# Optimization experiments

Hardware: AMD Instinct MI355X
Metric: run time of the kernel (lower is better)

Reference implementation:

```python
import jax, jax.numpy as jnp
from jax import lax


D_MODEL = 1024
BATCH = 16
SEQ = 2048
DEPTH = 4
DEC_BATCH = 8
DEC_SEQ = 2048

HEAD_DIM = 64
HGRN_WIDTH = (3 * D_MODEL) // 8
HGRN_HEADS = HGRN_WIDTH // HEAD_DIM
RWKV_WIDTH = (3 * D_MODEL) // 8
RWKV_HEADS = RWKV_WIDTH // HEAD_DIM
CONV_WIDTH = D_MODEL - HGRN_WIDTH - RWKV_WIDTH
DECAY_LORA = 32
ICLR_LORA = 32
GATE_LORA = 64
CONV_KERNEL = 31
CONV_PAD = (CONV_KERNEL - 1) // 2
FFN_HIDDEN = 4 * D_MODEL
CHUNK = 32
LN_EPS = 1e-5
RMS_EPS = 1e-6
GN_EPS = 64e-5
DN_ALPHA = (2 * DEPTH) ** 0.25
DN_BETA = (8 * DEPTH) ** -0.25

N_HGRN_COLS = 5 * HGRN_WIDTH
N_RWKV_COLS = 3 * RWKV_WIDTH + 2 * DECAY_LORA + 2 * ICLR_LORA + GATE_LORA
N_CONV_COLS = 2 * CONV_WIDTH
N_IN = N_HGRN_COLS + N_RWKV_COLS + N_CONV_COLS
IN_SPLITS = (N_HGRN_COLS, N_HGRN_COLS + N_RWKV_COLS)
RWKV_SPLITS = (RWKV_WIDTH, 2 * RWKV_WIDTH, 3 * RWKV_WIDTH,
               3 * RWKV_WIDTH + 2 * DECAY_LORA,
               3 * RWKV_WIDTH + 2 * DECAY_LORA + 2 * ICLR_LORA)


def _layer_norm(x, g, b, eps=LN_EPS):
    xf = x.astype(jnp.float32)
    mu = jnp.mean(xf, -1, keepdims=True)
    var = jnp.mean(jnp.square(xf - mu), -1, keepdims=True)
    return ((xf - mu) * lax.rsqrt(var + eps) * g.astype(jnp.float32) + b.astype(jnp.float32)).astype(x.dtype)


def _fwd_bwd(t2):
    return jnp.stack([t2[0], jnp.flip(t2[1], axis=1)])


def _hgrn2_chunkwise(q, log_f, k, v):
    *lead, L, K = q.shape
    V = v.shape[-1]
    n = L // CHUNK
    def blk(t):
        return t.reshape(*lead, n, CHUNK, t.shape[-1])
    q, log_f, k, v = blk(q), blk(log_f), blk(k), blk(v)
    lam = jnp.cumsum(log_f, axis=-2)
    lam_end = lam[..., -1:, :]
    q_dec = q * jnp.exp(lam)
    k_inv = k * jnp.exp(-lam)
    k_end = k * jnp.exp(lam_end - lam)
    upto_t = jnp.tril(jnp.ones((CHUNK, CHUNK), dtype=bool))
    scores = jnp.where(upto_t, jnp.einsum('...tk,...sk->...ts', q_dec, k_inv), 0.0)
    o_intra = jnp.einsum('...ts,...sv->...tv', scores, v)
    d_state = jnp.einsum('...sk,...sv->...kv', k_end, v)
    block_decay = jnp.exp(lam_end[..., 0, :])

    def step(S, inp):
        dec, dS = inp
        return dec[..., None] * S + dS, S

    s0 = jnp.zeros((*lead, K, V), jnp.float32)
    _, s_in = lax.scan(step, s0, (jnp.moveaxis(block_decay, -2, 0), jnp.moveaxis(d_state, -3, 0)))
    s_in = jnp.moveaxis(s_in, 0, -3)
    o_inter = jnp.einsum('...tk,...kv->...tv', q_dec, s_in)
    return (o_intra + o_inter).reshape(*lead, L, V)


def _hgrn2_mixer(cols, lb, norm_g):
    B, L, _ = cols.shape
    q, f_fw, f_bw, inp, g = jnp.split(cols.astype(jnp.float32), 5, axis=-1)
    lb = lb.astype(jnp.float32)[:, None, None, :]
    f = lb + (1.0 - lb) * jax.nn.sigmoid(jnp.stack([f_fw, f_bw]))

    def heads(t2):
        t2 = _fwd_bwd(t2)
        return t2.reshape(2, B, L, HGRN_HEADS, HEAD_DIM).transpose(0, 1, 3, 2, 4)

    o = _hgrn2_chunkwise(heads(jnp.stack([q, q])), heads(jnp.log(f)), heads(1.0 - f),
                         heads(jnp.stack([inp, inp])))
    o = o[0] + jnp.flip(o[1], axis=2)
    o = o.transpose(0, 2, 1, 3)
    o = o * lax.rsqrt(jnp.mean(jnp.square(o), -1, keepdims=True) + RMS_EPS) \
        * norm_g.astype(jnp.float32).reshape(HGRN_HEADS, HEAD_DIM)
    return o.reshape(B, L, HGRN_WIDTH) * jax.nn.silu(g)


def _rwkv7_step(S, inp):
    r, decay, k, v, kk, a = inp
    sa = jnp.einsum('dbhvk,dbhk->dbhv', S, -kk)
    S = S * decay[..., None, :] + sa[..., None] * (kk * a)[..., None, :] + v[..., None] * k[..., None, :]
    o = jnp.einsum('dbhvk,dbhk->dbhv', S, r)
    return S, o


def _rwkv7_mixer(cols, shift_mu, w0, w_up, a0, a_up, g_up, k_k, k_a, r_k, gn_g, gn_b):
    B, L, _ = cols.shape
    H, K, W = RWKV_HEADS, HEAD_DIM, RWKV_WIDTH
    u = cols.astype(jnp.float32)
    u_prev = jnp.pad(u[:, :-1], ((0, 0), (1, 0), (0, 0)))
    u_next = jnp.pad(u[:, 1:], ((0, 0), (0, 1), (0, 0)))
    u = u + shift_mu[0] * (u_prev - u) + shift_mu[1] * (u_next - u)
    r, k, v, wd, ad, gd = jnp.split(u, list(RWKV_SPLITS), axis=-1)
    wd = jnp.tanh(wd).reshape(B, L, 2, DECAY_LORA)
    ad = ad.reshape(B, L, 2, ICLR_LORA)
    w = -jax.nn.softplus(-(w0[:, None, None, :] + jnp.einsum('bldr,drc->dblc', wd, w_up))) - 0.5
    decay = jnp.exp(-jnp.exp(w.astype(jnp.float32)))
    a = jax.nn.sigmoid((a0[:, None, None, :] + jnp.einsum('bldr,drc->dblc', ad, a_up)).astype(jnp.float32))
    g = jnp.einsum('blr,rc->blc', jax.nn.sigmoid(gd), g_up).astype(jnp.float32)
    kk = (k * k_k).reshape(B, L, H, K)
    kk = (kk / jnp.maximum(jnp.linalg.norm(kk, axis=-1, keepdims=True), 1e-12)).reshape(B, L, W)
    k_dir = (k * (1.0 + (a - 1.0) * k_a)).astype(jnp.float32)

    def seq(t2):
        t2 = _fwd_bwd(t2.astype(jnp.float32))
        return jnp.moveaxis(t2.reshape(2, B, L, H, K), 2, 0)

    def shared(t):
        return seq(jnp.stack([t, t]))

    s0 = jnp.zeros((2, B, H, K, K), jnp.float32)
    _, o = lax.scan(_rwkv7_step, s0, (shared(r), seq(decay), seq(k_dir), shared(v), shared(kk), seq(a)))
    o = jnp.moveaxis(o, 0, 2)
    o = o[0] + jnp.flip(o[1], axis=1)
    mu_o = jnp.mean(o, -1, keepdims=True)
    var_o = jnp.mean(jnp.square(o - mu_o), -1, keepdims=True)
    o = (o - mu_o) * lax.rsqrt(var_o + GN_EPS) * gn_g.reshape(H, K) + gn_b.reshape(H, K)
    rh = r.reshape(B, L, H, K)
    kh = (0.5 * (k_dir[0] + k_dir[1])).reshape(B, L, H, K)
    vh = v.reshape(B, L, H, K)
    bonus = jnp.sum(rh * kh * r_k, -1, keepdims=True) * vh
    return ((o + bonus).reshape(B, L, W) * g).astype(jnp.float32)


def _conv_mixer(cols, conv_w, conv_b, ln_g, ln_b):
    val, gate = jnp.split(cols, 2, axis=-1)
    z = val * jax.nn.sigmoid(gate)
    z = lax.conv_general_dilated(z, conv_w[:, None, :], window_strides=(1,),
                                 padding=[(CONV_PAD, CONV_PAD)],
                                 dimension_numbers=('NWC', 'WIO', 'NWC'),
                                 feature_group_count=CONV_WIDTH) + conv_b
    return jax.nn.silu(_layer_norm(z, ln_g, ln_b))


def _encode(x, ln_in_g, ln_in_b, hgrn_lb_logits, w_in, hgrn_norm_g, rwkv_shift_mu, rwkv_w0,
            rwkv_w_up, rwkv_a0, rwkv_a_up, rwkv_g_up, rwkv_k_k, rwkv_k_a, rwkv_r_k, rwkv_gn_g,
            rwkv_gn_b, conv_w, conv_b, conv_ln_g, conv_ln_b, w_out, ln1_g, ln1_b, w_ffn_up,
            w_ffn_down, ln2_g, ln2_b):
    x = _layer_norm(x, ln_in_g, ln_in_b)
    lb_all = jnp.cumsum(jax.nn.softmax(hgrn_lb_logits.astype(jnp.float32), axis=1), axis=1)[:, :DEPTH]
    for l in range(DEPTH):
        proj = jnp.einsum('bld,dn->bln', x, w_in[l])
        h_cols, r_cols, c_cols = jnp.split(proj, list(IN_SPLITS), axis=-1)
        y_h = _hgrn2_mixer(h_cols, lb_all[:, l], hgrn_norm_g[l]).astype(x.dtype)
        y_r = _rwkv7_mixer(r_cols, rwkv_shift_mu[l], rwkv_w0[l], rwkv_w_up[l], rwkv_a0[l],
                           rwkv_a_up[l], rwkv_g_up[l], rwkv_k_k[l], rwkv_k_a[l], rwkv_r_k[l],
                           rwkv_gn_g[l], rwkv_gn_b[l]).astype(x.dtype)
        y_c = _conv_mixer(c_cols, conv_w[l], conv_b[l], conv_ln_g[l], conv_ln_b[l]).astype(x.dtype)
        mix = jnp.concatenate([y_h, y_r, y_c], axis=-1)
        x = _layer_norm(DN_ALPHA * x + jnp.einsum('bld,de->ble', mix, w_out[l]), ln1_g[l], ln1_b[l])
        hid = jnp.square(jax.nn.relu(jnp.einsum('bld,df->blf', x, w_ffn_up[l])))
        x = _layer_norm(DN_ALPHA * x + jnp.einsum('blf,fd->bld', hid, w_ffn_down[l]), ln2_g[l], ln2_b[l])
    return x


def setup_inputs(seed: int = 0) -> dict:
    key = jax.random.key(seed)
    ks = jax.random.split(key, 32)
    f32 = jnp.float32
    D, W, R, C = D_MODEL, HGRN_WIDTH, RWKV_WIDTH, CONV_WIDTH

    def nrm(k, shape, scale):
        return scale * jax.random.normal(k, shape, f32)

    return {
        'x_prompt': nrm(ks[0], (BATCH, SEQ, D), 1.0),
        'x_sample': nrm(ks[1], (DEC_BATCH, DEC_SEQ, D), 1.0),
        'ln_in_g': 1.0 + nrm(ks[2], (D,), 0.02),
        'ln_in_b': nrm(ks[3], (D,), 0.02),
        'hgrn_lb_logits': nrm(ks[4], (2, DEPTH + 1, W), 0.1),
        'w_in': nrm(ks[5], (DEPTH, D, N_IN), D ** -0.5),
        'hgrn_norm_g': 1.0 + nrm(ks[6], (DEPTH, W), 0.02),
        'rwkv_shift_mu': jax.random.uniform(ks[7], (DEPTH, 2, N_RWKV_COLS), f32, 0.0, 0.5),
        'rwkv_w0': jax.random.uniform(ks[8], (DEPTH, 2, R), f32, -3.0, 1.0),
        'rwkv_w_up': nrm(ks[9], (DEPTH, 2, DECAY_LORA, R), 0.1 * DECAY_LORA ** -0.5),
        'rwkv_a0': nrm(ks[10], (DEPTH, 2, R), 0.5),
        'rwkv_a_up': nrm(ks[11], (DEPTH, 2, ICLR_LORA, R), 0.1 * ICLR_LORA ** -0.5),
        'rwkv_g_up': nrm(ks[12], (DEPTH, GATE_LORA, R), GATE_LORA ** -0.5),
        'rwkv_k_k': 0.85 + nrm(ks[13], (DEPTH, R), 0.05),
        'rwkv_k_a': 1.0 + nrm(ks[14], (DEPTH, R), 0.05),
        'rwkv_r_k': nrm(ks[15], (DEPTH, RWKV_HEADS, HEAD_DIM), 0.1),
        'rwkv_gn_g': 1.0 + nrm(ks[16], (DEPTH, R), 0.02),
        'rwkv_gn_b': nrm(ks[17], (DEPTH, R), 0.02),
        'conv_w': nrm(ks[18], (DEPTH, CONV_KERNEL, C), CONV_KERNEL ** -0.5),
        'conv_b': nrm(ks[19], (DEPTH, C), 0.02),
        'conv_ln_g': 1.0 + nrm(ks[20], (DEPTH, C), 0.02),
        'conv_ln_b': nrm(ks[21], (DEPTH, C), 0.02),
        'w_out': nrm(ks[22], (DEPTH, D, D), DN_BETA * D ** -0.5),
        'ln1_g': 1.0 + nrm(ks[23], (DEPTH, D), 0.02),
        'ln1_b': nrm(ks[24], (DEPTH, D), 0.02),
        'w_ffn_up': nrm(ks[25], (DEPTH, D, FFN_HIDDEN), DN_BETA * D ** -0.5),
        'w_ffn_down': nrm(ks[26], (DEPTH, FFN_HIDDEN, D), DN_BETA * FFN_HIDDEN ** -0.5),
        'ln2_g': 1.0 + nrm(ks[27], (DEPTH, D), 0.02),
        'ln2_b': nrm(ks[28], (DEPTH, D), 0.02),
    }


def reference(x_prompt, x_sample, ln_in_g, ln_in_b, hgrn_lb_logits, w_in, hgrn_norm_g, rwkv_shift_mu,
              rwkv_w0, rwkv_w_up, rwkv_a0, rwkv_a_up, rwkv_g_up, rwkv_k_k, rwkv_k_a, rwkv_r_k,
              rwkv_gn_g, rwkv_gn_b, conv_w, conv_b, conv_ln_g, conv_ln_b, w_out, ln1_g, ln1_b,
# ... rest of the reference not shown
```

## Files before the change

### kernel.hip

```cpp
#include <hip/hip_runtime.h>
#include <hip/hip_cooperative_groups.h>
#include <cstdio>
#include <cstdint>
namespace cg = cooperative_groups;

#define LAS __attribute__((address_space(3)))
typedef unsigned short bf16_t;
typedef short bf16x8 __attribute__((ext_vector_type(8)));
typedef float f32x4 __attribute__((ext_vector_type(4)));
typedef unsigned u32x4 __attribute__((ext_vector_type(4)));
typedef unsigned u32x2 __attribute__((ext_vector_type(2)));

constexpr int D = 1024, SEQL = 2048, NSEQ = 24, MROWS = NSEQ * SEQL, DEPTH = 4, FFN = 4096;
constexpr int NIN = 3776, NINP = 3840, PS = 4096;
constexpr int RW = 384, NRW = 1344;
constexpr int P_YC = 0, P_Q = 256, P_I = 640, P_FF = 1024, P_FB = 1408, P_G = 1792;
constexpr int P_RW = 2176, P_R = P_RW, P_K = P_RW + 384, P_V = P_RW + 768, P_WD = P_RW + 1152, P_AD = P_RW + 1216, P_GD = P_RW + 1280;
constexpr int P_CV = 3520, P_CG = 3776;
constexpr float LN_EPS = 1e-5f, RMS_EPS = 1e-6f, GN_EPS = 64e-5f;
constexpr float DN_ALPHA = 1.681792830507429f;

constexpr size_t OFF_WIN = 0, SZ_WIN = (size_t)NINP * D * 2;
constexpr size_t OFF_WOUT = OFF_WIN + SZ_WIN, SZ_WOUT = (size_t)D * D * 2;
constexpr size_t OFF_WUP = OFF_WOUT + SZ_WOUT, SZ_WUP = (size_t)FFN * D * 2;
// ... 336 lines not shown

constexpr int RTC = 32;
#define RW_ISSUE(BUF, bk, bv, vvn) do { \
    DSR128(BUF[0], bk, 0); DSR128(BUF[1], bk, 16); DSR128(BUF[2], bk, 32); DSR128(BUF[3], bk, 48); \
    DSR128(BUF[4], bk, 256); DSR128(BUF[5], bk, 272); DSR128(BUF[6], bk, 288); DSR128(BUF[7], bk, 304); \
    DSR128(BUF[8], bk, 512); DSR128(BUF[9], bk, 528); DSR128(BUF[10], bk, 544); DSR128(BUF[11], bk, 560); \
    DSR128(BUF[12], bk, 768); DSR128(BUF[13], bk, 784); DSR128(BUF[14], bk, 800); DSR128(BUF[15], bk, 816); \
    DSR32(vvn, bv, 1024); } while (0)
#define RW_COMPUTE(BUF) do { \
    f32x4 sacc = S4[0] * BUF[0] + S4[1] * BUF[1]; sacc += S4[2] * BUF[2] + S4[3] * BUF[3]; \
    const float sa = xsum16(xsum32((sacc.x + sacc.y) + (sacc.z + sacc.w))); \
    f32x4 oacc = (f32x4){0.f, 0.f, 0.f, 0.f}; \
    _Pragma("unroll") for (int i_ = 0; i_ < 4; ++i_) { f32x4 sv = S4[i_] + (sa * BUF[4 + i_] + vv * BUF[8 + i_]); S4[i_] = sv; oacc += sv * BUF[12 + i_]; } \
    oval = xsum16(xsum32((oacc.x + oacc.y) + (oacc.z + oacc.w))); } while (0)

__device__ __forceinline__ void rwkv_scan_wg(const Params& p, int l, int pairIdx, LAS unsigned char* lds) {
    const int tid = opaque_tid(), wave = tid >> 6, lane = tid & 63;
    const int b = pairIdx / 6, h = pairIdx % 6;
    LAS float* ring = (LAS float*)lds;
    LAS float* lam = (LAS float*)(lds + 81920);
    const int dir = wave >> 2, rq = wave & 3;
    const int c = h * 64 + lane;
    const bf16_t* proj = (const bf16_t*)(p.ws + OFF_PROJ);
    bf16_t* o_r = (bf16_t*)(p.ws + OFF_T);
    constexpr int NCH = SEQL / RTC;
    const int kp = lane >> 4, row = lane & 15, v0 = rq * 16 + row;
    f32x4 S4[4];
#pragma unroll
    for (int k = 0; k < 4; ++k) S4[k] = (f32x4){0.f, 0.f, 0.f, 0.f};
    f32x4 A[16], B[16]; float vv = 0.f, vvn = 0.f, oval = 0.f;
    const unsigned ring_addr = (unsigned)(unsigned long long)ring + (unsigned)(dir * RTC * 1280);
    const unsigned lam_addr = (unsigned)(unsigned long long)lam + (unsigned)(dir * 4 * 256) + kp * 64;
    const unsigned offk = ring_addr + kp * 64, offv = ring_addr + v0 * 4;
    bf16_t* orow = o_r + ((size_t)dir * MROWS + (size_t)b * SEQL) * RW + h * 64 + v0;
    const float w0c = p.in[8][(l * 2 + dir) * RW + c], a0c = p.in[10][(l * 2 + dir) * RW + c];
    const float kkc = p.in[13][l * RW + c], kac = p.in[14][l * RW + c];
    const float* mu0 = p.in[7] + (size_t)(l * 2 + 0) * NRW; const float* mu1 = mu0 + NRW;
    const float mr0 = mu0[c], mr1 = mu1[c], mk0 = mu0[384 + c], mk1 = mu1[384 + c], mv0 = mu0[768 + c], mv1 = mu1[768 + c];
    const int lcol = lane < 32 ? 1152 + dir * 32 + lane : 1216 + dir * 32 + (lane - 32);
    const float ml0 = mu0[lcol], ml1 = mu1[lcol];
    bf16x8 Bw[4], Ba[4];
    {   const float* wu = p.in[9] + (size_t)((l * 2 + dir) * 32) * RW + h * 64 + (lane & 15); const float* au = p.in[11] + (size_t)((l * 2 + dir) * 32) * RW + h * 64 + (lane & 15);
#pragma unroll
        for (int ct = 0; ct < 4; ++ct)
#pragma unroll
            for (int jj = 0; jj < 8; ++jj) { const int r = (lane >> 4) * 8 + jj;
                Bw[ct][jj] = (short)f2bf(wu[(size_t)r * RW + ct * 16]); Ba[ct][jj] = (short)f2bf(au[(size_t)r * RW + ct * 16]); } }
#define RW_PREFETCH(CH) do { const int s0_ = (CH) * RTC + rq * 8; const int tlo_ = dir ? SEQL - 8 - s0_ : s0_; \
    _Pragma("unroll") for (int q = 0; q < 10; ++q) { int tr = tlo_ - 1 + q; tr = tr < 0 ? 0 : (tr >= SEQL ? SEQL - 1 : tr); \
        const bf16_t* pr = proj + ((size_t)b * SEQL + tr) * PS; \
        asm volatile("global_load_ushort %0, %1, off" : "+v"(pfd) : "v"(pr + P_R + c)); asm volatile("global_load_ushort %0, %1, off" : "+v"(pfd) : "v"(pr + P_K + c)); \
        asm volatile("global_load_ushort %0, %1, off" : "+v"(pfd) : "v"(pr + P_V + c)); asm volatile("global_load_ushort %0, %1, off" : "+v"(pfd) : "v"(pr + P_RW + lcol)); } } while (0)
    unsigned pfd = 0u;
    for (int chunk = 0; chunk < NCH; ++chunk) {
        {
            const int s0 = chunk * RTC + rq * 8;
            const int tlo = dir ? SEQL - 8 - s0 : s0;
            float rr[10], rk_[10], rv[10], rl[10];
#pragma unroll
            for (int q = 0; q < 10; ++q) {
                const int tr = tlo - 1 + q; const bool ok = (tr >= 0) && (tr < SEQL);
                const bf16_t* pr = proj + ((size_t)b * SEQL + (ok ? tr : 0)) * PS; const float m = ok ? 1.f : 0.f;
                rr[q] = m * bf2f(pr[P_R + c]); rk_[q] = m * bf2f(pr[P_K + c]); rv[q] = m * bf2f(pr[P_V + c]); rl[q] = m * bf2f(pr[P_RW + lcol]);
            }
            float rs[8], ks[8], vs[8], lo[8];
#pragma unroll
            for (int i = 0; i < 8; ++i) {
                const float rc = dir ? rr[8 - i] : rr[i + 1], rp = dir ? rr[7 - i] : rr[i], rn = dir ? rr[9 - i] : rr[i + 2];
                const float kc = dir ? rk_[8 - i] : rk_[i + 1], kp_ = dir ? rk_[7 - i] : rk_[i], kn = dir ? rk_[9 - i] : rk_[i + 2];
                const float vc = dir ? rv[8 - i] : rv[i + 1], vp = dir ? rv[7 - i] : rv[i], vn = dir ? rv[9 - i] : rv[i + 2];
                const float lc = dir ? rl[8 - i] : rl[i + 1], lp = dir ? rl[7 - i] : rl[i], ln = dir ? rl[9 - i] : rl[i + 2];
                rs[i] = rc + mr0 * (rp - rc) + mr1 * (rn - rc);
                ks[i] = kc + mk0 * (kp_ - kc) + mk1 * (kn - kc);
                vs[i] = vc + mv0 * (vp - vc) + mv1 * (vn - vc);
                lo[i] = lc + ml0 * (lp - lc) + ml1 * (ln - lc);
            }
            LAS unsigned short* xs = (LAS unsigned short*)(lds + 86016 + wave * 4096);
#pragma unroll
            for (int i = 0; i < 8; ++i) {
                const float e2 = __expf(2.f * lo[i]); const float th = 1.f - 2.f / (e2 + 1.f);
                xs[i * 64 + lane] = (unsigned short)f2bf(lane < 32 ? th : lo[i]);
            }
            WAVE_FENCE();
            const bf16x8 Aw = *(const LAS bf16x8*)(xs + (lane & 15) * 64 + (lane >> 4) * 8);
            const bf16x8 Aa = *(const LAS bf16x8*)(xs + (lane & 15) * 64 + 32 + (lane >> 4) * 8);
            f32x4 Dw[4], Da[4];
#pragma unroll
            for (int ct = 0; ct < 4; ++ct) {
                Dw[ct] = __builtin_amdgcn_mfma_f32_16x16x32_bf16(Aw, Bw[ct], (f32x4){0.f, 0.f, 0.f, 0.f}, 0, 0, 0);
                Da[ct] = __builtin_amdgcn_mfma_f32_16x16x32_bf16(Aa, Ba[ct], (f32x4){0.f, 0.f, 0.f, 0.f}, 0, 0, 0);
            }
            LAS float* wsf = (LAS float*)xs;
            WAVE_FENCE();
            if (lane < 32) {
#pragma unroll
                for (int ct = 0; ct < 4; ++ct)
#pragma unroll
                    for (int jj = 0; jj < 4; ++jj) {
                        wsf[((lane >> 4) * 4 + jj) * 64 + ct * 16 + (lane & 15)] = Dw[ct][jj];
                        wsf[(8 + (lane >> 4) * 4 + jj) * 64 + ct * 16 + (lane & 15)] = Da[ct][jj];
                    }
            }
            WAVE_FENCE();
            float lamr = 0.f;
#pragma unroll
            for (int i = 0; i < 8; ++i) {
                const int sl = rq * 8 + i;
                const float wpre = w0c + wsf[i * 64 + lane], apre = a0c + wsf[(8 + i) * 64 + lane];
                const float w = -__logf(1.f + __expf(-wpre)) - 0.5f;
                const float ew = __expf(w);
                const float a = sigmoidf_(apre);
                float kk = ks[i] * kkc; const float n2 = wave_sum(kk * kk); kk = kk / fmaxf(sqrtf(n2), 1e-12f);
                const float kd = ks[i] * (1.f + (a - 1.f) * kac);
                const float Lprev = __expf(-lamr); lamr += ew; const float Lcur = __expf(-lamr), Linv = __expf(lamr);
                LAS float* o = ring + (size_t)((dir * RTC + sl) * 5) * 64;
                o[0 * 64 + lane] = -kk * Lprev; o[1 * 64 + lane] = kk * a * Linv; o[2 * 64 + lane] = kd * Linv; o[3 * 64 + lane] = rs[i] * Lcur; o[4 * 64 + lane] = vs[i];
            }
            lam[(dir * 4 + rq) * 64 + lane] = __expf(-lamr);
        }
        __syncthreads();
        if (chunk + 1 < NCH) RW_PREFETCH(chunk + 1);
        {
            RW_ISSUE(A, offk, offv, vvn);
#pragma unroll 1
            for (int sub = 0; sub < 4; ++sub) {
#pragma unroll 1
                for (int it = 0; it < 4; ++it) {
                    const int sl = sub * 8 + it * 2;
                    const unsigned bk1 = offk + (sl + 1) * 1280, bv1 = offv + (sl + 1) * 1280, bk2 = bk1 + 1280, bv2 = bv1 + 1280;
                    const int s = chunk * RTC + sl;
                    LGKM0(); vv = vvn; RW_ISSUE(B, bk1, bv1, vvn); SCHEDB; RW_COMPUTE(A); SCHEDB;
                    if (kp == 0) { const int t = dir ? SEQL - 1 - s : s; orow[(size_t)t * RW] = (bf16_t)f2bf(oval); }
                    LGKM0(); vv = vvn; RW_ISSUE(A, bk2, bv2, vvn); SCHEDB; RW_COMPUTE(B); SCHEDB;
                    if (kp == 0) { const int t = dir ? SEQL - 2 - s : s + 1; orow[(size_t)t * RW] = (bf16_t)f2bf(oval); }
                }
                {   f32x4 L0, L1, L2, L3; const unsigned la = lam_addr + sub * 256;
                    DSR128(L0, la, 0); DSR128(L1, la, 16); DSR128(L2, la, 32); DSR128(L3, la, 48);
                    LGKM0();
                    S4[0] *= L0; S4[1] *= L1; S4[2] *= L2; S4[3] *= L3; SCHEDB; }
            }
            LGKM0();
            asm volatile("s_waitcnt vmcnt(0)" : "+v"(pfd) :: "memory");
        }
        __syncthreads();
    }
}

constexpr int TC = 16;
#define HG_ISSUE(BUF, bk, Q) do { \
    DSR128(BUF[0], bk, Q); DSR128(BUF[1], bk, Q + 16); DSR128(BUF[2], bk, Q + 32); DSR128(BUF[3], bk, Q + 48); \
    DSR128(BUF[4], bk, 256 + Q); DSR128(BUF[5], bk, 256 + Q + 16); DSR128(BUF[6], bk, 256 + Q + 32); DSR128(BUF[7], bk, 256 + Q + 48); \
    DSR128(BUF[8], bk, 512 + Q); DSR128(BUF[9], bk, 512 + Q + 16); DSR128(BUF[10], bk, 512 + Q + 32); DSR128(BUF[11], bk, 512 + Q + 48); } while (0)
#define HG_HALF(BUF, J) do { _Pragma("unroll") for (int i_ = 0; i_ < 4; ++i_) { \
    f32x4 sv = S4[4 * (J) + i_] * BUF[i_] + BUF[4 + i_] * iv; S4[4 * (J) + i_] = sv; oacc += sv * BUF[8 + i_]; } } while (0)

__device__ __forceinline__ void hgrn_scan_wg(const Params& p, int l, int grp, LAS unsigned char* lds) {
    const int tid = opaque_tid(), wave = tid >> 6, lane = tid & 63;
    constexpr int HTC = 16, NCH = SEQL / HTC;
    LAS float* ring = (LAS float*)lds;
    LAS float* lbt = (LAS float*)(lds + 4 * HTC * 4 * 64 * 4);
    bf16_t* proj = (bf16_t*)(p.ws + OFF_PROJ);
    for (int i = tid; i < 2 * RW; i += 512) { const int dr = i / RW, cc = i % RW; const float* lg = p.in[4] + (size_t)dr * 5 * RW + cc;
        float e[5], mx = -1e30f;
#pragma unroll
        for (int j = 0; j < 5; ++j) { e[j] = lg[j * RW]; mx = fmaxf(mx, e[j]); }
        float sum = 0.f, cum = 0.f;
#pragma unroll
        for (int j = 0; j < 5; ++j) { e[j] = __expf(e[j] - mx); sum += e[j]; if (j <= l) cum += e[j]; }
        lbt[i] = cum / sum; }
    __syncthreads();
    const int j = wave >> 1, half = wave & 1, kp = lane >> 5, col = half * 32 + (lane & 31);
    const int cch = grp * 4 + j;
    const int cdir = cch & 1, cb = (cch >> 1) / 6, chh = (cch >> 1) % 6;
    bf16_t* orow = proj + (size_t)cb * SEQL * PS + (cdir ? P_FB : P_FF) + chh * 64 + col;
    const bf16_t* prow = proj + (size_t)cb * SEQL * PS + chh * 64 + lane;
    const float lb = lbt[cdir * RW + chh * 64 + lane];
    f32x4 S4[8];
#pragma unroll
    for (int k = 0; k < 8; ++k) S4[k] = (f32x4){0.f, 0.f, 0.f, 0.f};
    f32x4 A[12], B[12], oacc = (f32x4){0.f, 0.f, 0.f, 0.f}; float iv = 0.f, ivn = 0.f;
    const unsigned ring_addr = (unsigned)(unsigned long long)ring;
    const unsigned cbase = ring_addr + (unsigned)((j * HTC) * 1024);
    const unsigned offk = cbase + kp * 128, offv = cbase + col * 4;
    for (int chunk = 0; chunk < NCH; ++chunk) {
        {
            float qv[8], fv[8], ivv[8];
#pragma unroll
            for (int i = 0; i < 8; ++i) {
                const int sl = half * 8 + i, s = chunk * HTC + sl, t = cdir ? SEQL - 1 - s : s;
                const bf16_t* pr = prow + (size_t)t * PS;
                qv[i] = bf2f(pr[P_Q]); fv[i] = bf2f(pr[cdir ? P_FB : P_FF]); ivv[i] = bf2f(pr[P_I]);
            }
#pragma unroll
            for (int i = 0; i < 8; ++i) {
                const int sl = half * 8 + i;
                const float f = lb + (1.f - lb) * sigmoidf_(fv[i]);
                LAS float* o = ring + (size_t)((j * HTC + sl) * 4) * 64;
                o[lane] = f; o[64 + lane] = 1.f - f; o[128 + lane] = qv[i]; o[192 + lane] = ivv[i];
            }
        }
        __syncthreads();
        {
            HG_ISSUE(A, offk, 0); DSR32(ivn, offv, 768);
#pragma unroll 1
            for (int sl = 0; sl < HTC; ++sl) {
                const unsigned bk = offk + sl * 1024, nbk = bk + 1024, nbv = offv + (sl + 1) * 1024;
                LGKM0(); iv = ivn; HG_ISSUE(B, bk, 64); SCHEDB; oacc = (f32x4){0.f, 0.f, 0.f, 0.f}; HG_HALF(A, 0); SCHEDB;
                LGKM0(); HG_ISSUE(A, nbk, 0); DSR32(ivn, nbv, 768); SCHEDB; HG_HALF(B, 1); SCHEDB;
                const float oval = xsum32((oacc.x + oacc.y) + (oacc.z + oacc.w));
                const int s = chunk * HTC + sl, t = cdir ? SEQL - 1 - s : s;
                if (kp == 0) orow[(size_t)t * PS] = (bf16_t)f2bf(oval);
            }
            LGKM0();
        }
        __syncthreads();
    }
}

__device__ __forceinline__ void conv_wg(const Params& p, int l, int first, int stride, LAS unsigned char* lds) {
    const int tid = opaque_tid(), wave = tid >> 6, lane = tid & 63;
    LAS float* z = (LAS float*)lds;
    LAS float* ot = (LAS float*)(lds + 62 * 256 * 4);
    bf16_t* proj = (bf16_t*)(p.ws + OFF_PROJ);
    const int ch = tid & 255, half = tid >> 8;
    float w[31];
#pragma unroll
    for (int j = 0; j < 31; ++j) w[j] = p.in[18][(size_t)(l * 31 + j) * 256 + ch];
    const float cb = p.in[19][l * 256 + ch];
    const f32x4 lg = ((const f32x4*)(p.in[20] + l * 256))[lane], lbv = ((const f32x4*)(p.in[21] + l * 256))[lane];
    for (int tile = first; tile < MROWS / 32; tile += stride) {
// ... 130 lines not shown
    convert_weights(p, 0, lds, widx, nw);
    for (int row = widx; row < MROWS; row += nw) {
        const float* src = row < 16 * SEQL ? p.in[0] + (size_t)row * D : p.in[1] + (size_t)(row - 16 * SEQL) * D;
        ln_row(src, x + (size_t)row * D, xb + (size_t)row * D, p.in[2], p.in[3], lane);
    }
    grid.sync();
    for (int l = 0; l < DEPTH; ++l) {
        {
            pg8::Gemm g{xb, win_t, MROWS, NINP, D, D}; pg8::StaticOrder S; S.init(MROWS, NINP, G, bid);
            pg8::EpiBf16<0> E{proj + 256, PS};
            for (int rep = 0; rep < REP_GIN; ++rep) pg8::gemm_phase(lds, g, S, E);
        }
        GSYNC();
        for (int rep = 0; rep < REP_SCAN; ++rep) {
            if (bid < 144) rwkv_scan_wg(p, l, bid, lds);
            else if (bid < 216) { if (rep == 0) hgrn_scan_wg(p, l, bid - 144, lds); }
            else { }
        }
        GSYNC();
        conv_wg(p, l, bid, G, lds);
        for (int rep = 0; rep < REP_COMB; ++rep) combine_phase(p, l, widx, nw, lds);
        GSYNC();
        {
            pg8::Gemm g{proj, wout_t, MROWS, D, D, PS}; pg8::StaticOrder S; S.init(MROWS, D, G, bid);
            pg8::EpiResid E{x, D, DN_ALPHA};
            pg8::gemm_phase(lds, g, S, E);
        }
        GSYNC();
        for (int row = widx; row < MROWS; row += 2 * nw) {
            const int r1 = row + nw;
            if (r1 < MROWS) ln_row2(x + (size_t)row * D, x + (size_t)r1 * D, x + (size_t)row * D, x + (size_t)r1 * D, xb + (size_t)row * D, xb + (size_t)r1 * D, p.in[23] + l * D, p.in[24] + l * D, lane);
// ... 46 lines not shown
```

Before: 13.35 ms.

## Split scan workgroups into producer and consumer waves with double-buffered chunks

The RWKV and HGRN scan kernels are rebuilt as warp-specialized pipelines. Some waves load and preprocess the next chunk (token shift, LoRA MFMA, decay factors) into double-buffered LDS rings, while the other waves run the recurrent state update on the current chunk. RWKV state waves now each hold two value rows. HGRN uses 3 channels per workgroup with a cumulative-decay formulation, so the grid for the HGRN scan grows to 96 workgroups. This overlaps global loads and gate math with the serial recurrence, at the cost of fewer waves on the recurrence and higher register pressure.

Result: faster. 12.79 ms (-4.2%).

```diff
diff --git a/kernel.hip b/kernel.hip
--- a/kernel.hip
+++ b/kernel.hip
@@ -374,151 +374,178 @@
     _Pragma("unroll") for (int i_ = 0; i_ < 4; ++i_) { f32x4 sv = S4[i_] + (sa * BUF[4 + i_] + vv * BUF[8 + i_]); S4[i_] = sv; oacc += sv * BUF[12 + i_]; } \
     oval = xsum16(xsum32((oacc.x + oacc.y) + (oacc.z + oacc.w))); } while (0)
 
+#define RW7_ISSUE(BUF, bk, bv, va, vb) do { \
+    DSR128(BUF[0], bk, 0); DSR128(BUF[1], bk, 16); DSR128(BUF[2], bk, 32); DSR128(BUF[3], bk, 48); \
+    DSR128(BUF[4], bk, 256); DSR128(BUF[5], bk, 272); DSR128(BUF[6], bk, 288); DSR128(BUF[7], bk, 304); \
+    DSR128(BUF[8], bk, 512); DSR128(BUF[9], bk, 528); DSR128(BUF[10], bk, 544); DSR128(BUF[11], bk, 560); \
+    DSR128(BUF[12], bk, 768); DSR128(BUF[13], bk, 784); DSR128(BUF[14], bk, 800); DSR128(BUF[15], bk, 816); \
+    DSR32(va, bv, 1024); DSR32(vb, bv, 1088); } while (0)
+#define RW7_COMPUTE(BUF) do { \
+    f32x4 sa0 = S4[0] * BUF[0] + S4[1] * BUF[1]; sa0 += S4[2] * BUF[2] + S4[3] * BUF[3]; \
+    f32x4 sa1 = S4[4] * BUF[0] + S4[5] * BUF[1]; sa1 += S4[6] * BUF[2] + S4[7] * BUF[3]; \
+    const float sA = xsum16(xsum32((sa0.x + sa0.y) + (sa0.z + sa0.w))), sB = xsum16(xsum32((sa1.x + sa1.y) + (sa1.z + sa1.w))); \
+    f32x4 oa0 = (f32x4){0.f, 0.f, 0.f, 0.f}, oa1 = (f32x4){0.f, 0.f, 0.f, 0.f}; \
+    _Pragma("unroll") for (int i_ = 0; i_ < 4; ++i_) { \
+        f32x4 s0 = S4[i_] + (sA * BUF[4 + i_] + vv0 * BUF[8 + i_]); S4[i_] = s0; oa0 += s0 * BUF[12 + i_]; \
+        f32x4 s1 = S4[4 + i_] + (sB * BUF[4 + i_] + vv1 * BUF[8 + i_]); S4[4 + i_] = s1; oa1 += s1 * BUF[12 + i_]; } \
+    oval0 = xsum16(xsum32((oa0.x + oa0.y) + (oa0.z + oa0.w))); oval1 = xsum16(xsum32((oa1.x + oa1.y) + (oa1.z + oa1.w))); } while (0)
+
 __device__ __forceinline__ void rwkv_scan_wg(const Params& p, int l, int pairIdx, LAS unsigned char* lds) {
     const int tid = opaque_tid(), wave = tid >> 6, lane = tid & 63;
     const int b = pairIdx / 6, h = pairIdx % 6;
+    constexpr int CT = 16, NCH = SEQL / CT;
     LAS float* ring = (LAS float*)lds;
     LAS float* lam = (LAS float*)(lds + 81920);
-    const int dir = wave >> 2, rq = wave & 3;
-    const int c = h * 64 + lane;
     const bf16_t* proj = (const bf16_t*)(p.ws + OFF_PROJ);
     bf16_t* o_r = (bf16_t*)(p.ws + OFF_T);
-    constexpr int NCH = SEQL / RTC;
-    const int kp = lane >> 4, row = lane & 15, v0 = rq * 16 + row;
-    f32x4 S4[4];
-#pragma unroll
-    for (int k = 0; k < 4; ++k) S4[k] = (f32x4){0.f, 0.f, 0.f, 0.f};
-    f32x4 A[16], B[16]; float vv = 0.f, vvn = 0.f, oval = 0.f;
-    const unsigned ring_addr = (unsigned)(unsigned long long)ring + (unsigned)(dir * RTC * 1280);
-    const unsigned lam_addr = (unsigned)(unsigned long long)lam + (unsigned)(dir * 4 * 256) + kp * 64;
-    const unsigned offk = ring_addr + kp * 64, offv = ring_addr + v0 * 4;
-    bf16_t* orow = o_r + ((size_t)dir * MROWS + (size_t)b * SEQL) * RW + h * 64 + v0;
-    const float w0c = p.in[8][(l * 2 + dir) * RW + c], a0c = p.in[10][(l * 2 + dir) * RW + c];
-    const float kkc = p.in[13][l * RW + c], kac = p.in[14][l * RW + c];
-    const float* mu0 = p.in[7] + (size_t)(l * 2 + 0) * NRW; const float* mu1 = mu0 + NRW;
-    const float mr0 = mu0[c], mr1 = mu1[c], mk0 = mu0[384 + c], mk1 = mu1[384 + c], mv0 = mu0[768 + c], mv1 = mu1[768 + c];
-    const int lcol = lane < 32 ? 1152 + dir * 32 + lane : 1216 + dir * 32 + (lane - 32);
-    const float ml0 = mu0[lcol], ml1 = mu1[lcol];
-    bf16x8 Bw[4], Ba[4];
-    {   const float* wu = p.in[9] + (size_t)((l * 2 + dir) * 32) * RW + h * 64 + (lane & 15); const float* au = p.in[11] + (size_t)((l * 2 + dir) * 32) * RW + h * 64 + (lane & 15);
-#pragma unroll
-        for (int ct = 0; ct < 4; ++ct)
-#pragma unroll
-            for (int jj = 0; jj < 8; ++jj) { const int r = (lane >> 4) * 8 + jj;
-                Bw[ct][jj] = (short)f2bf(wu[(size_t)r * RW + ct * 16]); Ba[ct][jj] = (short)f2bf(au[(size_t)r * RW + ct * 16]); } }
-#define RW_PREFETCH(CH) do { const int s0_ = (CH) * RTC + rq * 8; const int tlo_ = dir ? SEQL - 8 - s0_ : s0_; \
-    _Pragma("unroll") for (int q = 0; q < 10; ++q) { int tr = tlo_ - 1 + q; tr = tr < 0 ? 0 : (tr >= SEQL ? SEQL - 1 : tr); \
-        const bf16_t* pr = proj + ((size_t)b * SEQL + tr) * PS; \
-        asm volatile("global_load_ushort %0, %1, off" : "+v"(pfd) : "v"(pr + P_R + c)); asm volatile("global_load_ushort %0, %1, off" : "+v"(pfd) : "v"(pr + P_K + c)); \
-        asm volatile("global_load_ushort %0, %1, off" : "+v"(pfd) : "v"(pr + P_V + c)); asm volatile("global_load_ushort %0, %1, off" : "+v"(pfd) : "v"(pr + P_RW + lcol)); } } while (0)
-    unsigned pfd = 0u;
-    for (int chunk = 0; chunk < NCH; ++chunk) {
-        {
-            const int s0 = chunk * RTC + rq * 8;
-            const int tlo = dir ? SEQL - 8 - s0 : s0;
-            float rr[10], rk_[10], rv[10], rl[10];
-#pragma unroll
-            for (int q = 0; q < 10; ++q) {
-                const int tr = tlo - 1 + q; const bool ok = (tr >= 0) && (tr < SEQL);
-                const bf16_t* pr = proj + ((size_t)b * SEQL + (ok ? tr : 0)) * PS; const float m = ok ? 1.f : 0.f;
-                rr[q] = m * bf2f(pr[P_R + c]); rk_[q] = m * bf2f(pr[P_K + c]); rv[q] = m * bf2f(pr[P_V + c]); rl[q] = m * bf2f(pr[P_RW + lcol]);
-            }
-            float rs[8], ks[8], vs[8], lo[8];
-#pragma unroll
-            for (int i = 0; i < 8; ++i) {
-                const float rc = dir ? rr[8 - i] : rr[i + 1], rp = dir ? rr[7 - i] : rr[i], rn = dir ? rr[9 - i] : rr[i + 2];
-                const float kc = dir ? rk_[8 - i] : rk_[i + 1], kp_ = dir ? rk_[7 - i] : rk_[i], kn = dir ? rk_[9 - i] : rk_[i + 2];
-                const float vc = dir ? rv[8 - i] : rv[i + 1], vp = dir ? rv[7 - i] : rv[i], vn = dir ? rv[9 - i] : rv[i + 2];
-                const float lc = dir ? rl[8 - i] : rl[i + 1], lp = dir ? rl[7 - i] : rl[i], ln = dir ? rl[9 - i] : rl[i + 2];
-                rs[i] = rc + mr0 * (rp - rc) + mr1 * (rn - rc);
-                ks[i] = kc + mk0 * (kp_ - kc) + mk1 * (kn - kc);
-                vs[i] = vc + mv0 * (vp - vc) + mv1 * (vn - vc);
-                lo[i] = lc + ml0 * (lp - lc) + ml1 * (ln - lc);
-            }
-            LAS unsigned short* xs = (LAS unsigned short*)(lds + 86016 + wave * 4096);
-#pragma unroll
-            for (int i = 0; i < 8; ++i) {
-                const float e2 = __expf(2.f * lo[i]); const float th = 1.f - 2.f / (e2 + 1.f);
-                xs[i * 64 + lane] = (unsigned short)f2bf(lane < 32 ? th : lo[i]);
-            }
-            WAVE_FENCE();
-            const bf16x8 Aw = *(const LAS bf16x8*)(xs + (lane & 15) * 64 + (lane >> 4) * 8);
-            const bf16x8 Aa = *(const LAS bf16x8*)(xs + (lane & 15) * 64 + 32 + (lane >> 4) * 8);
-            f32x4 Dw[4], Da[4];
-#pragma unroll
-            for (int ct = 0; ct < 4; ++ct) {
-                Dw[ct] = __builtin_amdgcn_mfma_f32_16x16x32_bf16(Aw, Bw[ct], (f32x4){0.f, 0.f, 0.f, 0.f}, 0, 0, 0);
-                Da[ct] = __builtin_amdgcn_mfma_f32_16x16x32_bf16(Aa, Ba[ct], (f32x4){0.f, 0.f, 0.f, 0.f}, 0, 0, 0);
-            }
-            LAS float* wsf = (LAS float*)xs;
-            WAVE_FENCE();
-            if (lane < 32) {
-#pragma unroll
-                for (int ct = 0; ct < 4; ++ct)
-#pragma unroll
-                    for (int jj = 0; jj < 4; ++jj) {
-                        wsf[((lane >> 4) * 4 + jj) * 64 + ct * 16 + (lane & 15)] = Dw[ct][jj];
-                        wsf[(8 + (lane >> 4) * 4 + jj) * 64 + ct * 16 + (lane & 15)] = Da[ct][jj];
-                    }
-            }
-            WAVE_FENCE();
-            float lamr = 0.f;
-#pragma unroll
-            for (int i = 0; i < 8; ++i) {
-                const int sl = rq * 8 + i;
-                const float wpre = w0c + wsf[i * 64 + lane], apre = a0c + wsf[(8 + i) * 64 + lane];
-                const float w = -__logf(1.f + __expf(-wpre)) - 0.5f;
-                const float ew = __expf(w);
-                const float a = sigmoidf_(apre);
-                float kk = ks[i] * kkc; const float n2 = wave_sum(kk * kk); kk = kk / fmaxf(sqrtf(n2), 1e-12f);
-                const float kd = ks[i] * (1.f + (a - 1.f) * kac);
-                const float Lprev = __expf(-lamr); lamr += ew; const float Lcur = __expf(-lamr), Linv = __expf(lamr);
-                LAS float* o = ring + (size_t)((dir * RTC + sl) * 5) * 64;
-                o[0 * 64 + lane] = -kk * Lprev; o[1 * 64 + lane] = kk * a * Linv; o[2 * 64 + lane] = kd * Linv; o[3 * 64 + lane] = rs[i] * Lcur; o[4 * 64 + lane] = vs[i];
-            }
-            lam[(dir * 4 + rq) * 64 + lane] = __expf(-lamr);
-        }
+    if (wave < 4) {
+        const int dir = wave >> 1, half = wave & 1;
+        const int kp = lane >> 4, row = lane & 15, v0 = half * 32 + row;
+        f32x4 S4[8];
+#pragma unroll
+        for (int k = 0; k < 8; ++k) S4[k] = (f32x4){0.f, 0.f, 0.f, 0.f};
+        f32x4 A[16], B[16]; float vv0 = 0.f, vv1 = 0.f, vn0 = 0.f, vn1 = 0.f, oval0 = 0.f, oval1 = 0.f;
+        const unsigned ring_base = (unsigned)(unsigned long long)ring, lam_base = (unsigned)(unsigned long long)lam;
+        bf16_t* orow = o_r + ((size_t)dir * MROWS + (size_t)b * SEQL) * RW + h * 64 + v0;
         __syncthreads();
-        if (chunk + 1 < NCH) RW_PREFETCH(chunk + 1);
-        {
-            RW_ISSUE(A, offk, offv, vvn);
+        for (int chunk = 0; chunk < NCH; ++chunk) {
+            const unsigned rb = ring_base + (unsigned)((((chunk & 1) * 2 + dir) * CT) * 1280);
+            const unsigned offk = rb + kp * 64, offv = rb + v0 * 4;
+            const unsigned lam_addr = lam_base + (unsigned)((((chunk & 1) * 2 + dir) * 2) * 256) + kp * 64;
+            RW7_ISSUE(A, offk, offv, vn0, vn1);
 #pragma unroll 1
-            for (int sub = 0; sub < 4; ++sub) {
+            for (int sub = 0; sub < 2; ++sub) {
 #pragma unroll 1
                 for (int it = 0; it < 4; ++it) {
                     const int sl = sub * 8 + it * 2;
                     const unsigned bk1 = offk + (sl + 1) * 1280, bv1 = offv + (sl + 1) * 1280, bk2 = bk1 + 1280, bv2 = bv1 + 1280;
-                    const int s = chunk * RTC + sl;
-                    LGKM0(); vv = vvn; RW_ISSUE(B, bk1, bv1, vvn); SCHEDB; RW_COMPUTE(A); SCHEDB;
-                    if (kp == 0) { const int t = dir ? SEQL - 1 - s : s; orow[(size_t)t * RW] = (bf16_t)f2bf(oval); }
-                    LGKM0(); vv = vvn; RW_ISSUE(A, bk2, bv2, vvn); SCHEDB; RW_COMPUTE(B); SCHEDB;
-                    if (kp == 0) { const int t = dir ? SEQL - 2 - s : s + 1; orow[(size_t)t * RW] = (bf16_t)f2bf(oval); }
+                    const int s = chunk * CT + sl;
+                    LGKM0(); vv0 = vn0; vv1 = vn1; RW7_ISSUE(B, bk1, bv1, vn0, vn1); SCHEDB; RW7_COMPUTE(A); SCHEDB;
+                    if (kp == 0) { const int t = dir ? SEQL - 1 - s : s; orow[(size_t)t * RW] = (bf16_t)f2bf(oval0); orow[(size_t)t * RW + 16] = (bf16_t)f2bf(oval1); }
+                    LGKM0(); vv0 = vn0; vv1 = vn1; RW7_ISSUE(A, bk2, bv2, vn0, vn1); SCHEDB; RW7_COMPUTE(B); SCHEDB;
+                    if (kp == 0) { const int t = dir ? SEQL - 2 - s : s + 1; orow[(size_t)t * RW] = (bf16_t)f2bf(oval0); orow[(size_t)t * RW + 16] = (bf16_t)f2bf(oval1); }
                 }
                 {   f32x4 L0, L1, L2, L3; const unsigned la = lam_addr + sub * 256;
                     DSR128(L0, la, 0); DSR128(L1, la, 16); DSR128(L2, la, 32); DSR128(L3, la, 48);
                     LGKM0();
-                    S4[0] *= L0; S4[1] *= L1; S4[2] *= L2; S4[3] *= L3; SCHEDB; }
+                    S4[0] *= L0; S4[1] *= L1; S4[2] *= L2; S4[3] *= L3; S4[4] *= L0; S4[5] *= L1; S4[6] *= L2; S4[7] *= L3; SCHEDB; }
             }
             LGKM0();
-            asm volatile("s_waitcnt vmcnt(0)" : "+v"(pfd) :: "memory");
-        }
-        __syncthreads();
-    }
-}
-
-constexpr int TC = 16;
-#define HG_ISSUE(BUF, bk, Q) do { \
-    DSR128(BUF[0], bk, Q); DSR128(BUF[1], bk, Q + 16); DSR128(BUF[2], bk, Q + 32); DSR128(BUF[3], bk, Q + 48); \
-    DSR128(BUF[4], bk, 256 + Q); DSR128(BUF[5], bk, 256 + Q + 16); DSR128(BUF[6], bk, 256 + Q + 32); DSR128(BUF[7], bk, 256 + Q + 48); \
-    DSR128(BUF[8], bk, 512 + Q); DSR128(BUF[9], bk, 512 + Q + 16); DSR128(BUF[10], bk, 512 + Q + 32); DSR128(BUF[11], bk, 512 + Q + 48); } while (0)
-#define HG_HALF(BUF, J) do { _Pragma("unroll") for (int i_ = 0; i_ < 4; ++i_) { \
-    f32x4 sv = S4[4 * (J) + i_] * BUF[i_] + BUF[4 + i_] * iv; S4[4 * (J) + i_] = sv; oacc += sv * BUF[8 + i_]; } } while (0)
+            __syncthreads();
+        }
+    } else {
+        const int dir = (wave - 4) >> 1, sub = (wave - 4) & 1;
+        const int c = h * 64 + lane;
+        const float w0c = p.in[8][(l * 2 + dir) * RW + c], a0c = p.in[10][(l * 2 + dir) * RW + c];
+        const float kkc = p.in[13][l * RW + c], kac = p.in[14][l * RW + c];
+        const float* mu0 = p.in[7] + (size_t)(l * 2 + 0) * NRW; const float* mu1 = mu0 + NRW;
+        const float mr0 = mu0[c], mr1 = mu1[c], mk0 = mu0[384 + c], mk1 = mu1[384 + c], mv0 = mu0[768 + c], mv1 = mu1[768 + c];
+        const int lcol = lane < 32 ? 1152 + dir * 32 + lane : 1216 + dir * 32 + (lane - 32);
+        const float ml0 = mu0[lcol], ml1 = mu1[lcol];
+        bf16x8 Bw[4], Ba[4];
+        {   const float* wu = p.in[9] + (size_t)((l * 2 + dir) * 32) * RW + h * 64 + (lane & 15); const float* au = p.in[11] + (size_t)((l * 2 + dir) * 32) * RW + h * 64 + (lane & 15);
+#pragma unroll
+            for (int ct = 0; ct < 4; ++ct)
+#pragma unroll
+                for (int jj = 0; jj < 8; ++jj) { const int r = (lane >> 4) * 8 + jj;
+                    Bw[ct][jj] = (short)f2bf(wu[(size_t)r * RW + ct * 16]); Ba[ct][jj] = (short)f2bf(au[(size_t)r * RW + ct * 16]); } }
+        LAS unsigned short* xs = (LAS unsigned short*)(lds + 83968 + (wave - 4) * 4096);
+        unsigned pfd = 0u;
+        for (int chunk = 0; chunk <= NCH; ++chunk) {
+            if (chunk < NCH) {
+                asm volatile("s_waitcnt vmcnt(0)" : "+v"(pfd) :: "memory");
+                const int s0 = chunk * CT + sub * 8;
+                const int tlo = dir ? SEQL - 8 - s0 : s0;
+                float rr[10], rk_[10], rv[10], rl[10];
+#pragma unroll
+                for (int q = 0; q < 10; ++q) {
+                    const int tr = tlo - 1 + q; const bool ok = (tr >= 0) && (tr < SEQL);
+                    const bf16_t* pr = proj + ((size_t)b * SEQL + (ok ? tr : 0)) * PS; const float m = ok ? 1.f : 0.f;
+                    rr[q] = m * bf2f(pr[P_R + c]); rk_[q] = m * bf2f(pr[P_K + c]); rv[q] = m * bf2f(pr[P_V + c]); rl[q] = m * bf2f(pr[P_RW + lcol]);
+                }
+                float rs[8], ks[8], vs[8], lo[8];
+#pragma unroll
+                for (int i = 0; i < 8; ++i) {
+                    const float rc = dir ? rr[8 - i] : rr[i + 1], rp = dir ? rr[7 - i] : rr[i], rn = dir ? rr[9 - i] : rr[i + 2];
+                    const float kc = dir ? rk_[8 - i] : rk_[i + 1], kp_ = dir ? rk_[7 - i] : rk_[i], kn = dir ? rk_[9 - i] : rk_[i + 2];
+                    const float vc = dir ? rv[8 - i] : rv[i + 1], vp = dir ? rv[7 - i] : rv[i], vn = dir ? rv[9 - i] : rv[i + 2];
+                    const float lc = dir ? rl[8 - i] : rl[i + 1], lp = dir ? rl[7 - i] : rl[i], ln = dir ? rl[9 - i] : rl[i + 2];
+                    rs[i] = rc + mr0 * (rp - rc) + mr1 * (rn - rc);
+                    ks[i] = kc + mk0 * (kp_ - kc) + mk1 * (kn - kc);
+                    vs[i] = vc + mv0 * (vp - vc) + mv1 * (vn - vc);
+                    lo[i] = lc + ml0 * (lp - lc) + ml1 * (ln - lc);
+                }
+#pragma unroll
+                for (int i = 0; i < 8; ++i) {
+                    const float e2 = __expf(2.f * lo[i]); const float th = 1.f - 2.f / (e2 + 1.f);
+                    xs[i * 64 + lane] = (unsigned short)f2bf(lane < 32 ? th : lo[i]);
+                }
+                WAVE_FENCE();
+                const bf16x8 Aw = *(const LAS bf16x8*)(xs + (lane & 15) * 64 + (lane >> 4) * 8);
+                const bf16x8 Aa = *(const LAS bf16x8*)(xs + (lane & 15) * 64 + 32 + (lane >> 4) * 8);
+                f32x4 Dw[4], Da[4];
+#pragma unroll
+                for (int ct = 0; ct < 4; ++ct) {
+                    Dw[ct] = __builtin_amdgcn_mfma_f32_16x16x32_bf16(Aw, Bw[ct], (f32x4){0.f, 0.f, 0.f, 0.f}, 0, 0, 0);
+                    Da[ct] = __builtin_amdgcn_mfma_f32_16x16x32_bf16(Aa, Ba[ct], (f32x4){0.f, 0.f, 0.f, 0.f}, 0, 0, 0);
+                }
+                LAS float* wsf = (LAS float*)xs;
+                WAVE_FENCE();
+                if (lane < 32) {
+#pragma unroll
+                    for (int ct = 0; ct < 4; ++ct)
+#pragma unroll
+                        for (int jj = 0; jj < 4; ++jj) {
+                            wsf[((lane >> 4) * 4 + jj) * 64 + ct * 16 + (lane & 15)] = Dw[ct][jj];
+                            wsf[(8 + (lane >> 4) * 4 + jj) * 64 + ct * 16 + (lane & 15)] = Da[ct][jj];
+                        }
+                }
+                WAVE_FENCE();
+                const int pb = chunk & 1;
+                float lamr = 0.f;
+#pragma unroll
+                for (int i = 0; i < 8; ++i) {
+                    const int sl = sub * 8 + i;
+                    const float wpre = w0c + wsf[i * 64 + lane], apre = a0c + wsf[(8 + i) * 64 + lane];
+                    const float w = -__logf(1.f + __expf(-wpre)) - 0.5f;
+                    const float ew = __expf(w);
+                    const float a = sigmoidf_(apre);
+                    float kk = ks[i] * kkc; const float n2 = wave_sum(kk * kk); kk = kk / fmaxf(sqrtf(n2), 1e-12f);
+                    const float kd = ks[i] * (1.f + (a - 1.f) * kac);
+                    const float Lprev = __expf(-lamr); lamr += ew; const float Lcur = __expf(-lamr), Linv = __expf(lamr);
+                    LAS float* o = ring + (size_t)((((pb * 2 + dir) * CT) + sl) * 5) * 64;
+                    o[0 * 64 + lane] = -kk * Lprev; o[1 * 64 + lane] = kk * a * Linv; o[2 * 64 + lane] = kd * Linv; o[3 * 64 + lane] = rs[i] * Lcur; o[4 * 64 + lane] = vs[i];
+                }
+                lam[((pb * 2 + dir) * 2 + sub) * 64 + lane] = __expf(-lamr);
+                if (chunk + 1 < NCH) {
+                    const int s1 = (chunk + 1) * CT + sub * 8; const int tl1 = dir ? SEQL - 8 - s1 : s1;
+#pragma unroll
+                    for (int q = 0; q < 10; ++q) { int tr = tl1 - 1 + q; tr = tr < 0 ? 0 : (tr >= SEQL ? SEQL - 1 : tr);
+                        const bf16_t* pr = proj + ((size_t)b * SEQL + tr) * PS;
+                        asm volatile("global_load_ushort %0, %1, off" : "+v"(pfd) : "v"(pr + P_R + c)); asm volatile("global_load_ushort %0, %1, off" : "+v"(pfd) : "v"(pr + P_K + c));
+                        asm volatile("global_load_ushort %0, %1, off" : "+v"(pfd) : "v"(pr + P_V + c)); asm volatile("global_load_ushort %0, %1, off" : "+v"(pfd) : "v"(pr + P_RW + lcol)); }
+                }
+            }
+            __syncthreads();
+        }
+        asm volatile("s_waitcnt vmcnt(0)" : "+v"(pfd) :: "memory");
+    }
+}
+
+
+#define HG_ISSUE(BUF, bk) do { \
+    DSR128(BUF[0], bk, 0); DSR128(BUF[1], bk, 16); DSR128(BUF[2], bk, 32); DSR128(BUF[3], bk, 48); DSR128(BUF[4], bk, 64); DSR128(BUF[5], bk, 80); DSR128(BUF[6], bk, 96); DSR128(BUF[7], bk, 112); \
+    DSR128(BUF[8], bk, 256); DSR128(BUF[9], bk, 272); DSR128(BUF[10], bk, 288); DSR128(BUF[11], bk, 304); DSR128(BUF[12], bk, 320); DSR128(BUF[13], bk, 336); DSR128(BUF[14], bk, 352); DSR128(BUF[15], bk, 368); } while (0)
+#define HG_COMPUTE(BUF) do { f32x4 oacc = (f32x4){0.f, 0.f, 0.f, 0.f}; \
+    _Pragma("unroll") for (int i_ = 0; i_ < 8; ++i_) { f32x4 sv = S4[i_] + BUF[i_] * iv; S4[i_] = sv; oacc += sv * BUF[8 + i_]; } \
+    oval = xsum32((oacc.x + oacc.y) + (oacc.z + oacc.w)); } while (0)
 
 __device__ __forceinline__ void hgrn_scan_wg(const Params& p, int l, int grp, LAS unsigned char* lds) {
     const int tid = opaque_tid(), wave = tid >> 6, lane = tid & 63;
     constexpr int HTC = 16, NCH = SEQL / HTC;
     LAS float* ring = (LAS float*)lds;
-    LAS float* lbt = (LAS float*)(lds + 4 * HTC * 4 * 64 * 4);
+    LAS float* lam = (LAS float*)(lds + 73728);
+    LAS float* lbt = (LAS float*)(lds + 76800);
     bf16_t* proj = (bf16_t*)(p.ws + OFF_PROJ);
     for (int i = tid; i < 2 * RW; i += 512) { const int dr = i / RW, cc = i % RW; const float* lg = p.in[4] + (size_t)dr * 5 * RW + cc;
         float e[5], mx = -1e30f;
@@ -529,51 +556,98 @@
         for (int j = 0; j < 5; ++j) { e[j] = __expf(e[j] - mx); sum += e[j]; if (j <= l) cum += e[j]; }
         lbt[i] = cum / sum; }
     __syncthreads();
-    const int j = wave >> 1, half = wave & 1, kp = lane >> 5, col = half * 32 + (lane & 31);
-    const int cch = grp * 4 + j;
-    const int cdir = cch & 1, cb = (cch >> 1) / 6, chh = (cch >> 1) % 6;
-    bf16_t* orow = proj + (size_t)cb * SEQL * PS + (cdir ? P_FB : P_FF) + chh * 64 + col;
-    const bf16_t* prow = proj + (size_t)cb * SEQL * PS + chh * 64 + lane;
-    const float lb = lbt[cdir * RW + chh * 64 + lane];
-    f32x4 S4[8];
-#pragma unroll
-    for (int k = 0; k < 8; ++k) S4[k] = (f32x4){0.f, 0.f, 0.f, 0.f};
-    f32x4 A[12], B[12], oacc = (f32x4){0.f, 0.f, 0.f, 0.f}; float iv = 0.f, ivn = 0.f;
-    const unsigned ring_addr = (unsigned)(unsigned long long)ring;
-    const unsigned cbase = ring_addr + (unsigned)((j * HTC) * 1024);
-    const unsigned offk = cbase + kp * 128, offv = cbase + col * 4;
-    for (int chunk = 0; chunk < NCH; ++chunk) {
-        {
-            float qv[8], fv[8], ivv[8];
-#pragma unroll
-            for (int i = 0; i < 8; ++i) {
-                const int sl = half * 8 + i, s = chunk * HTC + sl, t = cdir ? SEQL - 1 - s : s;
-                const bf16_t* pr = prow + (size_t)t * PS;
-                qv[i] = bf2f(pr[P_Q]); fv[i] = bf2f(pr[cdir ? P_FB : P_FF]); ivv[i] = bf2f(pr[P_I]);
-            }
-#pragma unroll
-            for (int i = 0; i < 8; ++i) {
-                const int sl = half * 8 + i;
-                const float f = lb + (1.f - lb) * sigmoidf_(fv[i]);
-                LAS float* o = ring + (size_t)((j * HTC + sl) * 4) * 64;
-                o[lane] = f; o[64 + lane] = 1.f - f; o[128 + lane] = qv[i]; o[192 + lane] = ivv[i];
-            }
-        }
+    if (wave < 6) {
+        const int j = wave >> 1, half = wave & 1, kp = lane >> 5, col = half * 32 + (lane & 31);
+        const int cch = grp * 3 + j;
+        const int cdir = cch & 1, cb = (cch >> 1) / 6, chh = (cch >> 1) % 6;
+        bf16_t* orow = proj + (size_t)cb * SEQL * PS + (cdir ? P_FB : P_FF) + chh * 64 + col;
+        f32x4 S4[8];
+#pragma unroll
+        for (int k = 0; k < 8; ++k) S4[k] = (f32x4){0.f, 0.f, 0.f, 0.f};
+        f32x4 A[16], B[16]; float iv = 0.f, ivn = 0.f, oval = 0.f;
+        const unsigned ring_addr = (unsigned)(unsigned long long)ring, lam_base = (unsigned)(unsigned long long)lam;
         __syncthreads();
-        {
-            HG_ISSUE(A, offk, 0); DSR32(ivn, offv, 768);
+        for (int chunk = 0; chunk < NCH; ++chunk) {
+            const unsigned cbase = ring_addr + (unsigned)((((chunk & 1) * 3 + j) * HTC) * 768);
+            const unsigned offk = cbase + kp * 128, offv = cbase + col * 4;
+            const unsigned lam_addr = lam_base + (unsigned)((((chunk & 1) * 3 + j) * 2) * 256) + kp * 128;
+            HG_ISSUE(A, offk); DSR32(ivn, offv, 512);
 #pragma unroll 1
-            for (int sl = 0; sl < HTC; ++sl) {
-                const unsigned bk = offk + sl * 1024, nbk = bk + 1024, nbv = offv + (sl + 1) * 1024;
-                LGKM0(); iv = ivn; HG_ISSUE(B, bk, 64); SCHEDB; oacc = (f32x4){0.f, 0.f, 0.f, 0.f}; HG_HALF(A, 0); SCHEDB;
-                LGKM0(); HG_ISSUE(A, nbk, 0); DSR32(ivn, nbv, 768); SCHEDB; HG_HALF(B, 1); SCHEDB;
-                const float oval = xsum32((oacc.x + oacc.y) + (oacc.z + oacc.w));
-                const int s = chunk * HTC + sl, t = cdir ? SEQL - 1 - s : s;
-                if (kp == 0) orow[(size_t)t * PS] = (bf16_t)f2bf(oval);
+            for (int sub = 0; sub < 2; ++sub) {
+#pragma unroll 1
+                for (int it = 0; it < 4; ++it) {
+                    const int sl = sub * 8 + it * 2;
+                    const unsigned bk1 = offk + (sl + 1) * 768, bv1 = offv + (sl + 1) * 768, bk2 = bk1 + 768, bv2 = bv1 + 768;
+                    const int s = chunk * HTC + sl;
+                    LGKM0(); iv = ivn; HG_ISSUE(B, bk1); DSR32(ivn, bv1, 512); SCHEDB; HG_COMPUTE(A); SCHEDB;
+                    if (kp == 0) { const int t = cdir ? SEQL - 1 - s : s; orow[(size_t)t * PS] = (bf16_t)f2bf(oval); }
+                    LGKM0(); iv = ivn; HG_ISSUE(A, bk2); DSR32(ivn, bv2, 512); SCHEDB; HG_COMPUTE(B); SCHEDB;
+                    if (kp == 0) { const int t = cdir ? SEQL - 2 - s : s + 1; orow[(size_t)t * PS] = (bf16_t)f2bf(oval); }
+                }
+                {   f32x4 L[8]; const unsigned la = lam_addr + sub * 256;
+                    DSR128(L[0], la, 0); DSR128(L[1], la, 16); DSR128(L[2], la, 32); DSR128(L[3], la, 48); DSR128(L[4], la, 64); DSR128(L[5], la, 80); DSR128(L[6], la, 96); DSR128(L[7], la, 112);
+                    LGKM0();
+#pragma unroll
+                    for (int i_ = 0; i_ < 8; ++i_) S4[i_] *= L[i_];
+                    SCHEDB; }
             }
             LGKM0();
-        }
-        __syncthreads();
+            __syncthreads();
+        }
+    } else {
+        const int pw = wave - 6;
+        unsigned pfd = 0u;
+        for (int chunk = 0; chunk <= NCH; ++chunk) {
+            if (chunk < NCH) {
+                asm volatile("s_waitcnt vmcnt(0)" : "+v"(pfd) :: "memory");
+                float qv[24], fv[24], ivv[24];
+#pragma unroll
+                for (int uu = 0; uu < 3; ++uu) {
+                    const int u = pw * 3 + uu, j = u >> 1, hh = u & 1;
+                    const int ch = grp * 3 + j, dir = ch & 1, b = (ch >> 1) / 6, h = (ch >> 1) % 6;
+                    const bf16_t* prow = proj + (size_t)b * SEQL * PS + h * 64 + lane;
+#pragma unroll
+                    for (int i = 0; i < 8; ++i) {
+                        const int s = chunk * HTC + hh * 8 + i, t = dir ? SEQL - 1 - s : s;
+                        const bf16_t* pr = prow + (size_t)t * PS;
+                        qv[uu * 8 + i] = bf2f(pr[P_Q]); fv[uu * 8 + i] = bf2f(pr[dir ? P_FB : P_FF]); ivv[uu * 8 + i] = bf2f(pr[P_I]);
+                    }
+                }
+#pragma unroll
+                for (int uu = 0; uu < 3; ++uu) {
+                    const int u = pw * 3 + uu, j = u >> 1, hh = u & 1;
+                    const int ch = grp * 3 + j, dir = ch & 1, h = (ch >> 1) % 6;
+                    const float lb = lbt[dir * RW + h * 64 + lane];
+                    float Lc = 1.f;
+#pragma unroll
+                    for (int i = 0; i < 8; ++i) {
+                        const int sl = hh * 8 + i;
+                        const float f = lb + (1.f - lb) * sigmoidf_(fv[uu * 8 + i]);
+                        Lc *= f;
+                        LAS float* o = ring + (size_t)(((((chunk & 1) * 3 + j) * HTC) + sl) * 3) * 64;
+                        o[lane] = (1.f - f) / Lc; o[64 + lane] = qv[uu * 8 + i] * Lc; o[128 + lane] = ivv[uu * 8 + i];
+                    }
+                    lam[(((chunk & 1) * 3 + j) * 2 + hh) * 64 + lane] = Lc;
+                }
+                if (chunk + 1 < NCH) {
+#pragma unroll
+                    for (int uu = 0; uu < 3; ++uu) {
+                        const int u = pw * 3 + uu, j = u >> 1, hh = u & 1;
+                        const int ch = grp * 3 + j, dir = ch & 1, b = (ch >> 1) / 6, h = (ch >> 1) % 6;
+                        const bf16_t* prow = proj + (size_t)b * SEQL * PS + h * 64 + lane;
+#pragma unroll
+                        for (int i = 0; i < 8; ++i) {
+                            const int s = (chunk + 1) * HTC + hh * 8 + i, t = dir ? SEQL - 1 - s : s;
+                            const bf16_t* pr = prow + (size_t)t * PS;
+                            asm volatile("global_load_ushort %0, %1, off" : "+v"(pfd) : "v"(pr + P_Q)); asm volatile("global_load_ushort %0, %1, off" : "+v"(pfd) : "v"(pr + (dir ? P_FB : P_FF)));
+                            asm volatile("global_load_ushort %0, %1, off" : "+v"(pfd) : "v"(pr + P_I));
+                        }
+                    }
+                }
+            }
+            __syncthreads();
+        }
+        asm volatile("s_waitcnt vmcnt(0)" : "+v"(pfd) :: "memory");
     }
 }
 
@@ -734,7 +808,7 @@
         GSYNC();
         for (int rep = 0; rep < REP_SCAN; ++rep) {
             if (bid < 144) rwkv_scan_wg(p, l, bid, lds);
-            else if (bid < 216) { if (rep == 0) hgrn_scan_wg(p, l, bid - 144, lds); }
+            else if (bid < 240) { if (rep == 0) hgrn_scan_wg(p, l, bid - 144, lds); }
             else { }
         }
         GSYNC();
```
